# Optimization experiments

Hardware: AMD Instinct MI355X
Metric: run time of the kernel (lower is better)

The kernel has to match this reference:

```python
import math
import jax, jax.numpy as jnp
from jax import lax

D_MODEL = 1024
BATCH = 16
SEQ = 2048
DEPTH = 4

GRID_W = 64
CTX_LEN = 256
N_MIXERS = 4
KIND_POOL = 0
KIND_CONV = 1
KIND_MLA = 2
KIND_DIFF = 3
ATTN_KINDS = (KIND_MLA, KIND_DIFF)
Q_BLOCK = 128
ROPE_BASE = 10000.0
NORM_EPS = 1e-6
D_FF = 4 * D_MODEL
POOL_WINDOWS = (2, 4, 8, 16)
POOL_GROUP = D_MODEL // len(POOL_WINDOWS)
CONV_WIDTH = 3
MLA_HEADS = D_MODEL // 128
MLA_NOPE = 128
MLA_ROPE = 64
MLA_V = 128
MLA_Q_LORA = 3 * D_MODEL // 8
MLA_KV_LORA = D_MODEL // 4
MLA_SCALE = (MLA_NOPE + MLA_ROPE) ** -0.5
DIFF_HEADS = D_MODEL // 128
DIFF_HEAD_DIM = D_MODEL // (2 * DIFF_HEADS)
DIFF_SCALE = DIFF_HEAD_DIM ** -0.5


def rms_norm(x, g):
    xf = x.astype(jnp.float32)
    y = xf * lax.rsqrt(jnp.mean(xf * xf, axis=-1, keepdims=True) + NORM_EPS)
    return (y * g.astype(jnp.float32)).astype(x.dtype)


def modulate(h, shift, scale):
    return h * (1.0 + scale) + shift


def axial_rope_tables(rows, rot_dim):
    t = jnp.arange(rows * GRID_W)
    row = (t // GRID_W).astype(jnp.float32)
    col = (t % GRID_W).astype(jnp.float32)
    n = rot_dim // 2
    inv_freq = ROPE_BASE ** (-jnp.arange(0, n, 2, dtype=jnp.float32) / n)

    def table(pos):
        ang = pos[:, None] * inv_freq[None, :]
        ang = jnp.concatenate([ang, ang], axis=-1)
        return (jnp.cos(ang), jnp.sin(ang))

    return table(row) + table(col)


def _rotate(x, cos, sin):
    half = x.shape[-1] // 2
    x1, x2 = x[..., :half], x[..., half:]
    return x * cos + jnp.concatenate([-x2, x1], axis=-1) * sin


def apply_axial_rope(x, rope):
    cos_r, sin_r, cos_c, sin_c = rope
    extra = x.ndim - 3

    def bc(t):
        return t.reshape((1, t.shape[0]) + (1,) * extra + (t.shape[1],))

    n = x.shape[-1] // 2
    xf = x.astype(jnp.float32)
    out = jnp.concatenate([_rotate(xf[..., :n], bc(cos_r), bc(sin_r)),
                           _rotate(xf[..., n:], bc(cos_c), bc(sin_c))], axis=-1)
    return out.astype(x.dtype)


def sweep_query_blocks(fn, *qs):
    b, length = qs[0].shape[:2]
    nb = length // Q_BLOCK
    blocks = tuple(jnp.moveaxis(q.reshape((b, nb, Q_BLOCK) + q.shape[2:]), 1, 0) for q in qs)
    out = lax.map(lambda blk: fn(*blk), blocks)
    return jnp.moveaxis(out, 0, 1).reshape((b, length) + out.shape[3:])


def pool_mixer(h, w_grp, scale):
    b, length, _ = h.shape
    hf = h.astype(jnp.float32)
    cs = jnp.concatenate([jnp.zeros_like(hf[:, :1]), jnp.cumsum(hf, axis=1)], axis=1)
    t = jnp.arange(length)
    parts = []
    for g, w in enumerate(POOL_WINDOWS):
        lo = w // 2
        hi = w - 1 - lo
        start = jnp.clip(t - lo, 0, length)
        end = jnp.clip(t + hi + 1, 0, length)
        sl = slice(g * POOL_GROUP, (g + 1) * POOL_GROUP)
        csg = cs[..., sl]
        win_sum = jnp.take(csg, end, axis=1) - jnp.take(csg, start, axis=1)
        count = (end - start).astype(jnp.float32)[None, :, None]
        parts.append(win_sum / count - hf[..., sl])
    d = jnp.stack(parts, axis=2).astype(h.dtype)
    y = jnp.einsum('blgc,gcd->blgd', d, w_grp).reshape(b, length, D_MODEL)
    return y * scale


def short_conv_mixer(h, w_in, conv_w, w_out):
    length = h.shape[1]
    b_gate, c_gate, v = jnp.split(h @ w_in, 3, axis=-1)
    u = c_gate * v
    pad = CONV_WIDTH // 2
    up = jnp.pad(u, ((0, 0), (pad, pad), (0, 0)))
    z = up[:, 0:length] * conv_w[0]
    for k in range(1, CONV_WIDTH):
        z = z + up[:, k:k + length] * conv_w[k]
    return (b_gate * z) @ w_out


def mla_mixer(h, hc, w_down, g_q, g_kv, w_uq, w_ukv, w_o, rope, need_ctx):
    def parse_q(a_q, rot):
        cq = rms_norm(a_q, g_q)
        q = (cq @ w_uq).reshape(a_q.shape[:2] + (MLA_HEADS, MLA_NOPE + MLA_ROPE))
        qn, qr = q[..., :MLA_NOPE], q[..., MLA_NOPE:]
        if rot is not None:
            qr = apply_axial_rope(qr, rot)
        return qn, qr

    def parse_kv(a_kv, rot):
        ckv = rms_norm(a_kv[..., :MLA_KV_LORA], g_kv)
        kr = a_kv[..., MLA_KV_LORA:]
        if rot is not None:
            kr = apply_axial_rope(kr, rot)
        kv = (ckv @ w_ukv).reshape(a_kv.shape[:2] + (MLA_HEADS, MLA_NOPE + MLA_V))
        return kv[..., :MLA_NOPE], kr, kv[..., MLA_NOPE:]

    def attend(qn, qr, kn, kr, v):
        def blk(qn_b, qr_b):
            s = (jnp.einsum('bqhd,bkhd->bhqk', qn_b, kn, preferred_element_type=jnp.float32)
                 + jnp.einsum('bqhr,bkr->bhqk', qr_b, kr, preferred_element_type=jnp.float32)) * MLA_SCALE
            p = jax.nn.softmax(s, axis=-1).astype(v.dtype)
            return jnp.einsum('bhqk,bkhd->bqhd', p, v)
        o = sweep_query_blocks(blk, qn, qr)
        return o.reshape(o.shape[:2] + (MLA_HEADS * MLA_V,)) @ w_o

    a = h @ w_down
    qn, qr = parse_q(a[..., :MLA_Q_LORA], rope)
    kn, kr, v = parse_kv(a[..., MLA_Q_LORA:], rope)
    if need_ctx:
        ac = hc @ w_down
        qn_c, qr_c = parse_q(ac[..., :MLA_Q_LORA], None)
        kn_c, kr_c, v_c = parse_kv(ac[..., MLA_Q_LORA:], None)
    else:
        kn_c, kr_c, v_c = parse_kv(hc @ w_down[:, MLA_Q_LORA:], None)
    y = attend(qn, qr, jnp.concatenate([kn, kn_c], axis=1), jnp.concatenate([kr, kr_c], axis=1),
               jnp.concatenate([v, v_c], axis=1))
    yc = attend(qn_c, qr_c, kn_c, kr_c, v_c) if need_ctx else None
    return y, yc


def diff_mixer(h, hc, w_qkv, lam_vecs, g_subln, w_o, lam_init, rope, need_ctx):
    lv = lam_vecs.astype(jnp.float32)
    lam = jnp.exp(jnp.sum(lv[0] * lv[1])) - jnp.exp(jnp.sum(lv[2] * lv[3])) + lam_init

    def heads_qk(t):
        return t.reshape(t.shape[:2] + (DIFF_HEADS, 2, DIFF_HEAD_DIM))

    def heads_v(t):
        return t.reshape(t.shape[:2] + (DIFF_HEADS, 2 * DIFF_HEAD_DIM))

    def attend(q, k, v):
        def blk(q_b):
            s = jnp.einsum('bqhjd,bkhjd->bhjqk', q_b, k, preferred_element_type=jnp.float32) * DIFF_SCALE
            p = jax.nn.softmax(s, axis=-1)
            a = p[:, :, 0] - lam * p[:, :, 1]
            return jnp.einsum('bhqk,bkhd->bqhd', a.astype(v.dtype), v)
        o = sweep_query_blocks(blk, q)
        o = rms_norm(o, g_subln) * (1.0 - lam_init)
        return o.reshape(o.shape[:2] + (D_MODEL,)) @ w_o

    q, k, v = jnp.split(h @ w_qkv, 3, axis=-1)
    q = apply_axial_rope(heads_qk(q), rope)
    k = apply_axial_rope(heads_qk(k), rope)
    v = heads_v(v)
    if need_ctx:
        qc, kc, vc = jnp.split(hc @ w_qkv, 3, axis=-1)
        qc = heads_qk(qc)
    else:
        kc, vc = jnp.split(hc @ w_qkv[:, D_MODEL:], 2, axis=-1)
    kc, vc = heads_qk(kc), heads_v(vc)
    y = attend(q, jnp.concatenate([k, kc], axis=1), jnp.concatenate([v, vc], axis=1))
    yc = attend(qc, kc, vc) if need_ctx else None
    return y, yc


def sqrelu_mlp(h, w1, w2):
    return jnp.square(jax.nn.relu(h @ w1)) @ w2


def setup_inputs(seed: int = 0) -> dict:
    key = jax.random.key(seed)
    k = jax.random.split(key, 24)

    def nrm(i, shape, scale):
        return jax.random.normal(k[i], shape, jnp.float32) * scale

    n_pool = len(range(KIND_POOL, DEPTH, N_MIXERS))
    n_conv = len(range(KIND_CONV, DEPTH, N_MIXERS))
    n_mla = len(range(KIND_MLA, DEPTH, N_MIXERS))
    n_diff = len(range(KIND_DIFF, DEPTH, N_MIXERS))
    D = D_MODEL
    return dict(
        x=nrm(0, (BATCH, SEQ, D), 1.0),
        c=nrm(1, (BATCH, D), 1.0),
        ctx=nrm(2, (BATCH, CTX_LEN, D), 1.0),
        c_ctx=nrm(3, (D,), 1.0),
        ada_w=nrm(4, (DEPTH, D, 6 * D), 0.5 * D ** -0.5),
        ada_b=nrm(5, (DEPTH, 6 * D), 0.02),
        norm_g=1.0 + nrm(6, (DEPTH, 4, D), 0.05),
        ffn_w1=nrm(7, (DEPTH, D, D_FF), D ** -0.5),
        ffn_w2=nrm(8, (DEPTH, D_FF, D), D_FF ** -0.5),
        pool_w=nrm(9, (n_pool, len(POOL_WINDOWS), POOL_GROUP, POOL_GROUP), POOL_GROUP ** -0.5),
        pool_scale=1.0 + nrm(10, (n_pool, D), 0.1),
        conv_in_w=nrm(11, (n_conv, D, 3 * D), D ** -0.5),
        conv_w=nrm(12, (n_conv, CONV_WIDTH, D), CONV_WIDTH ** -0.5),
        conv_out_w=nrm(13, (n_conv, D, D), D ** -0.5),
        mla_w_down=nrm(14, (n_mla, D, MLA_Q_LORA + MLA_KV_LORA + MLA_ROPE), D ** -0.5),
        mla_g_q=1.0 + nrm(15, (n_mla, MLA_Q_LORA), 0.05),
        mla_g_kv=1.0 + nrm(16, (n_mla, MLA_KV_LORA), 0.05),
        mla_w_uq=nrm(17, (n_mla, MLA_Q_LORA, MLA_HEADS * (MLA_NOPE + MLA_ROPE)), MLA_Q_LORA ** -0.5),
        mla_w_ukv=nrm(18, (n_mla, MLA_KV_LORA, MLA_HEADS * (MLA_NOPE + MLA_V)), MLA_KV_LORA ** -0.5),
        mla_w_o=nrm(19, (n_mla, MLA_HEADS * MLA_V, D), (MLA_HEADS * MLA_V) ** -0.5),
        diff_w_qkv=nrm(20, (n_diff, D, 3 * D), D ** -0.5),
        diff_lambda=nrm(21, (n_diff, 4, DIFF_HEAD_DIM), 0.1),
        diff_g_subln=1.0 + nrm(22, (n_diff, 2 * DIFF_HEAD_DIM), 0.05),
        diff_w_o=nrm(23, (n_diff, D, D), D ** -0.5),
    )


def reference(x, c, ctx, c_ctx, ada_w, ada_b, norm_g, ffn_w1, ffn_w2, pool_w, pool_scale,
              conv_in_w, conv_w, conv_out_w, mla_w_down, mla_g_q, mla_g_kv, mla_w_uq, mla_w_ukv,
              mla_w_o, diff_w_qkv, diff_lambda, diff_g_subln, diff_w_o):
    rows = x.shape[1] // GRID_W
    rope_mla = axial_rope_tables(rows, MLA_ROPE)
    rope_diff = axial_rope_tables(rows, DIFF_HEAD_DIM)
    silu_c = jax.nn.silu(c)
    silu_cc = jax.nn.silu(c_ctx)
    xc = ctx
    for i in range(DEPTH):
        kind = i % N_MIXERS
        j = i // N_MIXERS
        ctx_out = i < DEPTH - 1
        ctx_in = ctx_out or kind in ATTN_KINDS
        sh_m, sc_m, gt_m, sh_f, sc_f, gt_f = jnp.split(
            (silu_c @ ada_w[i] + ada_b[i])[:, None, :], 6, axis=-1)
        h = modulate(rms_norm(x, norm_g[i, 0]), sh_m, sc_m)
        hc = None
        if ctx_in:
            mc = jnp.split(silu_cc @ ada_w[i] + ada_b[i], 6)
            hc = modulate(rms_norm(xc, norm_g[i, 0]), mc[0], mc[1])
        if kind == KIND_POOL:
            y = pool_mixer(h, pool_w[j], pool_scale[j])
            yc = pool_mixer(hc, pool_w[j], pool_scale[j]) if ctx_out else None
        elif kind == KIND_CONV:
            y = short_conv_mixer(h, conv_in_w[j], conv_w[j], conv_out_w[j])
            yc = short_conv_mixer(hc, conv_in_w[j], conv_w[j], conv_out_w[j]) if ctx_out else None
        elif kind == KIND_MLA:
            y, yc = mla_mixer(h, hc, mla_w_down[j], mla_g_q[j], mla_g_kv[j], mla_w_uq[j],
                              mla_w_ukv[j], mla_w_o[j], rope_mla, ctx_out)
        else:
            lam_init = 0.8 - 0.6 * math.exp(-0.3 * i)
            y, yc = diff_mixer(h, hc, diff_w_qkv[j], diff_lambda[j], diff_g_subln[j], diff_w_o[j],
                               lam_init, rope_diff, ctx_out)
        x = x + gt_m * rms_norm(y, norm_g[i, 1])
        hf = modulate(rms_norm(x, norm_g[i, 2]), sh_f, sc_f)
        x = x + gt_f * rms_norm(sqrelu_mlp(hf, ffn_w1[i], ffn_w2[i]), norm_g[i, 3])
        if ctx_out:
            xc = xc + mc[2] * rms_norm(yc, norm_g[i, 1])
            hcf = modulate(rms_norm(xc, norm_g[i, 2]), mc[3], mc[4])
# ... rest of the reference not shown
```

## Files before the change

### kernel.hip

```cpp
#include <hip/hip_runtime.h>
#include <hip/hip_cooperative_groups.h>
#include <cstdio>
#include <cstdint>
namespace cg = cooperative_groups;

#ifndef MK_ONE_LAUNCH
#define MK_ONE_LAUNCH 1
#endif

#define LAS __attribute__((address_space(3)))
typedef unsigned short bf16_t;
typedef short bf16x8 __attribute__((ext_vector_type(8)));
typedef short s16x4 __attribute__((ext_vector_type(4)));
typedef float f32x4 __attribute__((ext_vector_type(4)));
typedef float f32x16 __attribute__((ext_vector_type(16)));
typedef unsigned u32x4 __attribute__((ext_vector_type(4)));
typedef unsigned u32x2 __attribute__((ext_vector_type(2)));

constexpr int DM = 1024, NB = 16, SEQ = 2048, CTXL = 256, MLAT = NB * SEQ, MCTX = NB * CTXL, MALL = MLAT + MCTX;
constexpr float EPS = 1e-6f;
constexpr int NTHREADS = 512;
#ifndef MLA_NQL
#define MLA_NQL 4
#endif
constexpr int LDS_BYTES = (32768 + 49152 + 2048 + MLA_NQL * 8192) > 131072 ? (32768 + 49152 + 2048 + MLA_NQL * 8192) : 131072;

constexpr size_t WS_XC = 0;
constexpr size_t WS_H = WS_XC + (size_t)MCTX * DM * 4;
constexpr size_t WS_T1 = WS_H + (size_t)MALL * DM * 2;
constexpr size_t WS_W = WS_T1 + (size_t)MALL * 4096 * 2;
constexpr size_t W_ELTS = 45154304;
constexpr size_t WS_MOD = WS_W + W_ELTS * 2;
constexpr size_t WS_RS = WS_MOD + (size_t)4 * 17 * 6144 * 4;
constexpr size_t WS_ROPE = WS_RS + (size_t)MALL * 4;
constexpr size_t WS_SCR = WS_ROPE + 8192;
constexpr size_t WS_BAR = WS_SCR + (size_t)256 * 64 * 512 * 4;
constexpr size_t WS_END = WS_BAR + 256;
static_assert(WS_SCR % 256 == 0 && WS_MOD % 256 == 0 && WS_RS % 256 == 0 && WS_ROPE % 256 == 0, "align");
static_assert(WS_END <= 536870912ull, "workspace budget");
constexpr size_t W_FFN = 0;
constexpr size_t W_POOL = 33554432;
constexpr size_t W_CIN = W_POOL + 262144;
constexpr size_t W_COUT = W_CIN + 3145728;
constexpr size_t W_DOWN = W_COUT + 1048576;
constexpr size_t W_UQ = W_DOWN + 786432;
constexpr size_t W_UKV = W_UQ + 589824;
constexpr size_t W_MO = W_UKV + 524288;
constexpr size_t W_DQKV = W_MO + 1048576;
constexpr size_t W_DO = W_DQKV + 3145728;
static_assert(W_DO + 1048576 == W_ELTS, "weights");
constexpr size_t T_Q = 0;
constexpr size_t T_KV = T_Q + (size_t)MALL * 1536;
constexpr size_t T_CQ = T_KV + (size_t)MALL * 2048;
constexpr size_t T_KR = T_CQ + (size_t)MALL * 384;
constexpr size_t T_AB = T_KV;
static_assert(T_KR + (size_t)MALL * 64 <= (size_t)MALL * 4096, "arena");

struct Params {
    const float *x, *c, *ctx, *c_ctx, *ada_w, *ada_b, *norm_g, *ffn_w1, *ffn_w2, *pool_w, *pool_scale, *conv_in_w, *conv_w, *conv_out_w,
        *mla_w_down, *mla_g_q, *mla_g_kv, *mla_w_uq, *mla_w_ukv, *mla_w_o, *diff_w_qkv, *diff_lambda, *diff_g_subln, *diff_w_o;
    float* out; unsigned char* ws; int ph_lo, ph_hi;
};

__device__ __forceinline__ int tid_opaque() { int t = threadIdx.x; asm volatile("" : "+v"(t)); return t; }
__device__ __forceinline__ unsigned cvt_pk_bf16(float lo, float hi) { unsigned r; asm volatile("v_cvt_pk_bf16_f32 %0, %1, %2" : "=v"(r) : "v"(lo), "v"(hi)); return r; }
__device__ __forceinline__ float bf_lo(unsigned w) { return __uint_as_float(w << 16); }
__device__ __forceinline__ float bf_hi(unsigned w) { return __uint_as_float(w & 0xffff0000u); }
__device__ __forceinline__ float wave_sum(float v) {
#pragma unroll
    for (int o = 32; o >= 1; o >>= 1) v += __shfl_xor(v, o);
    return v;
}
__device__ __forceinline__ int modrow(int row) { return row < MLAT ? (row >> 11) : NB; }
__device__ __forceinline__ void load_bf4(const bf16_t* p, float* v) { const u32x2 w = *(const u32x2*)p; v[0] = bf_lo(w.x); v[1] = bf_hi(w.x); v[2] = bf_lo(w.y); v[3] = bf_hi(w.y); }
__device__ __forceinline__ void store_bf4(bf16_t* p, float a, float b, float c, float d) { u32x2 w; w.x = cvt_pk_bf16(a, b); w.y = cvt_pk_bf16(c, d); *(u32x2*)p = w; }

constexpr int BM = 256, BK = 64, HALF = 128, HTB = HALF * BK * 2;
__device__ __forceinline__ int lds_byte(int r, int c) { const int st = (r >> 4) * 2 + (c >> 5), rr = r & 15, cc = c & 31, ob = rr * 64 + cc * 2; return st * 1024 + (ob ^ (((ob >> 9) & 1) << 5)); }
__device__ __forceinline__ void stage_rc(int b, int& R, int& C) { const int st = b / 1024, sb = b % 1024, swz = sb ^ (((sb >> 9) & 1) << 5); R = (st >> 1) * 16 + swz / 64; C = (st & 1) * 32 + (swz % 64) / 2; }

struct Unit { int pm, pn, ks, nt; };
struct GemmP { const bf16_t* A; const bf16_t* Bt; int lda, ldb, K, nM, nN, a_pn_off, ksplit, a_tiled, rev, magicN; };
struct EpiP { bf16_t* O; int ldo; int mode; const float* colscale; const float* rope; bf16_t* Opart; };

__device__ __forceinline__ bool unit_next(const GemmP& g, int i, Unit& u) {
    const int nMf = g.ksplit > 1 ? 128 : g.nM;
    const int nwg = nMf * g.nN; const int L = i * (int)gridDim.x + (g.rev ? (int)gridDim.x - 1 - (int)blockIdx.x : (int)blockIdx.x);
    if (L >= nwg) {
        if (g.ksplit <= 1) return false;
        const int idx = L - nwg; if (idx >= (g.nM - nMf) * 16) return false;
        u.pm = nMf + (idx >> 4); const int r = idx & 15; u.pn = r >> 2; u.ks = r & 3; u.nt = g.K >> 8; return true;
    }
    int wgid = L; { const int q = nwg >> 3, xcd = wgid & 7, off = wgid >> 3; wgid = xcd * q + off; }
    const int w8 = wgid >> 3, gid = (w8 * g.magicN) >> 16, rem = wgid - gid * 8 * g.nN;
    u.pm = gid * 8 + (rem & 7); u.pn = rem >> 3; u.ks = -1; u.nt = g.K >> 6; return true;
}

__device__ __forceinline__ void epi_store(const f32x4 (&acc)[2][2][4][2], const Unit& u, int wr, int wc, int fr, int fq, const EpiP& e) {
    const int row0 = u.pm * BM + wr * 64 + fr;
    if (e.mode < 2) {
        const int col0 = u.pn * BM + wc * 32 + 8 * fq;
#pragma unroll
        for (int bj = 0; bj < 2; ++bj) {
            const int c = col0 + bj * HALF;
            f32x4 cs0 = {1.f, 1.f, 1.f, 1.f}, cs1 = {1.f, 1.f, 1.f, 1.f};
            if (e.mode == 0 && e.colscale) { cs0 = *(const f32x4*)(e.colscale + c); cs1 = *(const f32x4*)(e.colscale + c + 4); }
#pragma unroll
            for (int ai = 0; ai < 2; ++ai)
#pragma unroll
                for (int m = 0; m < 4; ++m) {
                    const int row = row0 + ai * HALF + m * 16;
                    f32x4 v0 = acc[ai][bj][m][0], v1 = acc[ai][bj][m][1];
                    if (e.mode == 1) {
#pragma unroll
                        for (int j = 0; j < 4; ++j) { const float a = fmaxf(v0[j], 0.f), b = fmaxf(v1[j], 0.f); v0[j] = a * a; v1[j] = b * b; }
                    } else { v0 *= cs0; v1 *= cs1; }
                    bf16_t* rowp = (u.ks < 0 ? e.O + (size_t)row * e.ldo : e.Opart + ((size_t)u.ks * MCTX + (row - MLAT)) * 1024) + c;
                    if (e.mode == 1)
                        rowp = (bf16_t*)((char*)e.O + ((size_t)(u.pm * 64 + u.pn * 4 + bj * 2 + (wc >> 1))) * 32768 + ai * 16384 + (((wr * 4 + m) * 2 + (wc & 1)) * 1024) + (fr * 4 + fq) * 16);
                    u32x4 w; w.x = cvt_pk_bf16(v0[0], v0[1]); w.y = cvt_pk_bf16(v0[2], v0[3]); w.z = cvt_pk_bf16(v1[0], v1[1]); w.w = cvt_pk_bf16(v1[2], v1[3]);
                    *(u32x4*)rowp = w;
                }
        }
        return;
    }
    const int col0 = u.pn * BM + wc * 32 + 4 * fq;
#pragma unroll
    for (int bj = 0; bj < 2; ++bj) {
        const int c = col0 + bj * HALF;
        int kind = 0;
        if (e.mode == 2) { if (c < 2048) kind = ((c >> 5) & 1) ? 2 : 1; }
        else { const int d = c % 192; if (d >= 128) kind = (d >= 160) ? 2 : 1; }
#pragma unroll
        for (int ai = 0; ai < 2; ++ai)
#pragma unroll
            for (int m = 0; m < 4; ++m) {
                const int row = row0 + ai * HALF + m * 16;
                f32x4 v0 = acc[ai][bj][m][0], v1 = acc[ai][bj][m][1];
                if (kind != 0 && row < MLAT) {
                    const int t = row & (SEQ - 1); const int pos = (kind == 1) ? (t >> 6) : (t & 63);
// ... 209 lines not shown
    _Pragma("unroll") for (int c_ = 0; c_ < KCH; ++c_) *(bf16x8*)(K_lds + (b) * SHM_K + kwo[c_]) = sr_[i].ks[c_]; } while (0)
#define RESC(al) do { if (__any((al) < 1.f)) { if (hi == 0) al_l[r32] = (al); asm volatile("s_waitcnt lgkmcnt(0)" ::: "memory"); \
    _Pragma("unroll") for (int d = 0; d < 4; ++d) _Pragma("unroll") for (int r = 0; r < 16; ++r) o[d][r] *= al_l[crow(r, hi)]; } } while (0)
#define QKT(P0, P1, KB) do { P0 = f32x16{}; P1 = f32x16{}; \
    _Pragma("unroll") for (int d0 = 0; d0 < ND0; ++d0) { \
      const bf16x8 b0 = *(const bf16x8*)((KB) + kb[d0 & 3] + (d0 >> 2) * 128); \
      const bf16x8 b1 = *(const bf16x8*)((KB) + kb[d0 & 3] + (d0 >> 2) * 128 + 32 * KP); \
      const bf16x8 qf = (d0 < NQR) ? qr[d0 < NQR ? d0 : 0] : *(const bf16x8*)(QL + (d0 - NQR) * 8192); \
      P0 = __builtin_amdgcn_mfma_f32_32x32x16_bf16(b0, qf, P0, 0, 0, 0); \
      P1 = __builtin_amdgcn_mfma_f32_32x32x16_bf16(b1, qf, P1, 0, 0, 0); } } while (0)
    f32x16 pA0, pA1, pB0, pB1; float mnA, mnB, alA, alB; bf16x8 pa0, pa1, pa2, pa3; const int NT = a.NT;
    constexpr int SE = 0, SO = SDEPTH - 1;
    SLOAD(SE, 0); asm volatile("s_waitcnt vmcnt(0)" ::: "memory"); SWRITE(0, SE); __syncthreads();
    QKT(pA0, pA1, K_lds); partialSM(pA0, pA1, m_reg, mnA, alA, a.C, a.thr);
    SLOAD(SO, 1); if (SDEPTH == 2 && 2 < NT) SLOAD(SE, 2);
    SWRITE(1, SO); __syncthreads();
    for (int j = 1; j + 1 < NT; j += 2) {
        SBAR(); QKT(pB0, pB1, K_lds + SHM_K);
        finishSM(pA0, pA1, alA, l_reg, pa0, pa1, pa2, pa3); SBAR();
        SLOAD(SO, j + SDEPTH); SBAR();
        pv_d0(o, vb0, pa0, pa1, pa2, pa3); partialSM(pB0, pB1, m_reg, mnB, alB, a.C, a.thr);
        __syncthreads(); SWRITE(0, SE);
        RESC(alB); __syncthreads();
        SBAR(); QKT(pA0, pA1, K_lds);
        finishSM(pB0, pB1, alB, l_reg, pa0, pa1, pa2, pa3); SBAR();
        if (SDEPTH == 1 || j + 3 < NT) SLOAD(SE, j + 1 + SDEPTH); SBAR();
        pv_d0(o, vb0 + SHM_V, pa0, pa1, pa2, pa3); partialSM(pA0, pA1, m_reg, mnA, alA, a.C, a.thr);
        __syncthreads(); SWRITE(1, SO);
        RESC(alA); __syncthreads();
    }
    SBAR(); QKT(pB0, pB1, K_lds + SHM_K);
    finishSM(pA0, pA1, alA, l_reg, pa0, pa1, pa2, pa3); SBAR();
    pv_d0(o, vb0, pa0, pa1, pa2, pa3); partialSM(pB0, pB1, m_reg, mnB, alB, a.C, a.thr);
    __syncthreads(); RESC(alB);
    finishSM(pB0, pB1, alB, l_reg, pa0, pa1, pa2, pa3); SBAR();
    pv_d0(o, vb0 + SHM_V, pa0, pa1, pa2, pa3);
    if (hi == 0) li_l[r32] = l_reg; asm volatile("s_waitcnt lgkmcnt(0)" ::: "memory");
#pragma unroll
    for (int r = 0; r < 16; ++r) { const float rl = __builtin_amdgcn_rcpf(li_l[crow(r, hi)]);
#pragma unroll
        for (int d = 0; d < 4; ++d) o[d][r] *= rl; }
    __syncthreads();
#undef KROW
#undef SLOAD
#undef SWRITE
#undef RESC
#undef QKT
}

__device__ __forceinline__ void phase_attn_mla(const Params& p, char* lds) {
    const bf16_t* T1 = (const bf16_t*)(p.ws + WS_T1); bf16_t* O = (bf16_t*)(p.ws + WS_H);
    const int tid = tid_opaque(), wid = tid >> 6, lane = tid & 63, r32 = lane & 31, hi = lane >> 5;
    const float scale = 0.07216878364870322f;
    for (int it = blockIdx.x; it < 1024 + 128; it += gridDim.x) {
        int b, h, row0; AttnArgs a;
        if (it < 1024) {
            int itm = it;
            if (gridDim.x == 256) { const int w = it & 255, rnd = it >> 8, xcd = w & 7, slot = w >> 3; itm = ((rnd * 32 + xcd * 4 + (slot >> 3)) << 3) | (slot & 7); }
            b = itm >> 6; h = (itm >> 3) & 7; const int qb = itm & 7; row0 = b * SEQ + qb * 256; a.nlat = 32; a.NT = 36; }
        else { const int i2 = it - 1024; b = i2 >> 3; h = i2 & 7; row0 = MLAT + b * CTXL; a.nlat = 0; a.NT = 4; }
        a.lat0 = b * SEQ; a.ctx0 = MLAT + b * CTXL;
        a.Q = T1 + T_Q + (size_t)row0 * 1536 + h * 192; a.ldq = 1536;
        a.Kn = T1 + T_KV + h * 256; a.ldk = 2048; a.Kr = T1 + T_KR; a.ldkr = 64;
        a.V = T1 + T_KV + h * 256 + 128; a.ldv = 2048;
        a.C = scale * 1.4426950408889634f; a.thr = 8.f / scale;
        f32x16 o[4];
        attn_core<192, 128, 1536, 2048, 64, 2048, MLA_NQL, 1>(a, lds, o);
        bf16_t* Ow = O + (size_t)(row0 + wid * 32 + 4 * hi) * 1024 + h * 128 + r32;
        asm volatile("" : "+v"(Ow));
#pragma unroll
        for (int r = 0; r < 16; ++r) { bf16_t* Or = Ow + (size_t)((r & 3) + 8 * (r >> 2)) * 1024;
#pragma unroll
            for (int d0 = 0; d0 < 4; ++d0) Or[d0 * 32] = (bf16_t)(cvt_pk_bf16(o[d0][r], 0.f) & 0xffffu); }
    }
}

__device__ __forceinline__ void phase_attn_diff(const Params& p, char* lds) {
    const bf16_t* T1 = (const bf16_t*)(p.ws + WS_T1); bf16_t* O = (bf16_t*)(p.ws + WS_H);
    const int tid = tid_opaque(), wid = tid >> 6, lane = tid & 63, r32 = lane & 31, hi = lane >> 5;
    float* scr0 = (float*)(p.ws + WS_SCR) + ((size_t)blockIdx.x * 512 + tid) * 64;
    const float scale = 0.125f;
    const float lam_init = 0.8f - 0.6f * 0.40656965974059917f;
    float lam;
    { const float* lv = p.diff_lambda; float s1 = 0.f, s2 = 0.f;
      for (int k = 0; k < 64; ++k) { s1 += lv[k] * lv[64 + k]; s2 += lv[128 + k] * lv[192 + k]; }
      lam = expf(s1) - expf(s2) + lam_init; }
    float gs[4];
#pragma unroll
    for (int d0 = 0; d0 < 4; ++d0) gs[d0] = p.diff_g_subln[d0 * 32 + r32] * (1.0f - lam_init);
    for (int it = blockIdx.x; it < 1024; it += gridDim.x) {
        int itm = it;
        if (gridDim.x == 256) { const int w = it & 255, rnd = it >> 8, xcd = w & 7, slot = w >> 3; itm = ((rnd * 32 + xcd * 4 + (slot >> 3)) << 3) | (slot & 7); }
        const int b = itm >> 6, h = (itm >> 3) & 7, qb = itm & 7, row0 = b * SEQ + qb * 256;
#pragma unroll 1
        for (int j = 0; j < 2; ++j) {
            AttnArgs a; a.nlat = 32; a.NT = 36; a.lat0 = b * SEQ; a.ctx0 = MLAT + b * CTXL;
            a.Q = T1 + (size_t)row0 * 3072 + h * 128 + j * 64; a.ldq = 3072;
            a.Kn = T1 + 1024 + h * 128 + j * 64; a.ldk = 3072; a.Kr = a.Kn; a.ldkr = 3072;
            a.V = T1 + 2048 + h * 128; a.ldv = 3072;
            a.C = scale * 1.4426950408889634f; a.thr = 8.f / scale;
            f32x16 o[4];
            attn_core<64, 64, 3072, 3072, 3072, 3072, 0, 2>(a, lds, o);
            float* scr = scr0; asm volatile("" : "+v"(scr));
            if (j == 0) {
#pragma unroll
                for (int r = 0; r < 16; ++r) { f32x4 t = {o[0][r], o[1][r], o[2][r], o[3][r]}; *(f32x4*)(scr + 4 * r) = t; }
            } else {
                bf16_t* Ow = O + (size_t)(row0 + wid * 32 + 4 * hi) * 1024 + h * 128 + r32;
                asm volatile("" : "+v"(Ow));
#pragma unroll
                for (int r = 0; r < 16; ++r) {
                    const f32x4 t = *(const f32x4*)(scr + 4 * r);
                    const float v0 = t[0] - lam * o[0][r], v1 = t[1] - lam * o[1][r], v2 = t[2] - lam * o[2][r], v3 = t[3] - lam * o[3][r];
                    float ss = v0 * v0 + v1 * v1 + v2 * v2 + v3 * v3;
#pragma unroll
                    for (int x = 16; x >= 1; x >>= 1) ss += __shfl_xor(ss, x);
                    const float rs = rsqrtf(ss * (1.0f / 128.0f) + EPS);
                    bf16_t* Or = Ow + (size_t)((r & 3) + 8 * (r >> 2)) * 1024;
                    Or[0] = (bf16_t)(cvt_pk_bf16(v0 * rs * gs[0], 0.f) & 0xffffu); Or[32] = (bf16_t)(cvt_pk_bf16(v1 * rs * gs[1], 0.f) & 0xffffu);
                    Or[64] = (bf16_t)(cvt_pk_bf16(v2 * rs * gs[2], 0.f) & 0xffffu); Or[96] = (bf16_t)(cvt_pk_bf16(v3 * rs * gs[3], 0.f) & 0xffffu);
                }
            }
        }
    }
}

__device__ __forceinline__ const float* xin_row(const Params& p, int row, bool from_input) {
    if (from_input) return row < MLAT ? p.x + (size_t)row * DM : p.ctx + (size_t)(row - MLAT) * DM;
    return row < MLAT ? p.out + (size_t)row * DM : (const float*)(p.ws + WS_XC) + (size_t)(row - MLAT) * DM;
}
__device__ __forceinline__ float* xout_row(const Params& p, int row) {
    return row < MLAT ? p.out + (size_t)row * DM : (float*)(p.ws + WS_XC) + (size_t)(row - MLAT) * DM;
}

__device__ __forceinline__ void phase_rn(const Params& p, int layer, int stage, const bf16_t* Y, int nrows, int npart) {
    const int tid = tid_opaque(), wid = tid >> 6, lane = tid & 63;
    const float* MOD = (const float*)(p.ws + WS_MOD); bf16_t* H = (bf16_t*)(p.ws + WS_H);
    const int gate_c = stage == 0 ? 2 : 5;
    const float* gA = p.norm_g + (layer * 4 + (stage == 0 ? 1 : 3)) * DM;
    const bool has_next = !(layer == 3 && stage == 1);
    const int nl = stage == 0 ? layer : layer + 1;
    const float* gB = p.norm_g + ((has_next ? nl : 0) * 4 + (stage == 0 ? 2 : 0)) * DM;
    const int sh_c = stage == 0 ? 3 : 0, sc_c = stage == 0 ? 4 : 1;
    const bool from_input = (layer == 0 && stage == 0);
    for (int row = (blockIdx.x * 8 + wid) * 2; row < nrows; row += gridDim.x * 16) {
        const int mr = modrow(row);
        const float* xi = xin_row(p, row, from_input); float* xo = xout_row(p, row);
        const bool lat = row < MLAT, xin_bf = lat && !from_input, xout_bf = lat && has_next;
        bf16_t* xb = (bf16_t*)p.out + (size_t)(lat ? row : 0) * 2048;
        const bf16_t* y = Y + (size_t)row * DM;
        const float* mg = MOD + ((size_t)layer * 17 + mr) * 6144 + gate_c * DM;
        u32x2 yw[2][4]; f32x4 xx[2][4], gg[4], gt[4];
#pragma unroll
        for (int q = 0; q < 2; ++q)
#pragma unroll
            for (int i = 0; i < 4; ++i) { yw[q][i] = *(const u32x2*)(y + q * DM + i * 256 + lane * 4); if (xin_bf) { float t4[4]; load_bf4(xb + q * 2048 + i * 256 + lane * 4, t4); xx[q][i] = (f32x4){t4[0], t4[1], t4[2], t4[3]}; } else xx[q][i] = *(const f32x4*)(xi + q * DM + i * 256 + lane * 4); }
#pragma unroll
        for (int i = 0; i < 4; ++i) { gg[i] = *(const f32x4*)(gA + i * 256 + lane * 4); gt[i] = *(const f32x4*)(mg + i * 256 + lane * 4); }
        float yv[2][16]; float ss[2] = {0.f, 0.f};
#pragma unroll
        for (int q = 0; q < 2; ++q)
#pragma unroll
            for (int i = 0; i < 4; ++i) { yv[q][4 * i] = bf_lo(yw[q][i].x); yv[q][4 * i + 1] = bf_hi(yw[q][i].x); yv[q][4 * i + 2] = bf_lo(yw[q][i].y); yv[q][4 * i + 3] = bf_hi(yw[q][i].y); }
        if (npart > 1 && row >= MLAT) {
            const bf16_t* yp = (const bf16_t*)(p.ws + WS_SCR) + (size_t)(row - MLAT) * DM;
#pragma unroll
            for (int q = 0; q < 2; ++q)
#pragma unroll
                for (int i = 0; i < 4; ++i) { float a4[4] = {0.f, 0.f, 0.f, 0.f};
                    for (int k = 0; k < npart; ++k) { float t4[4]; load_bf4(yp + (size_t)k * MCTX * DM + q * DM + i * 256 + lane * 4, t4); a4[0] += t4[0]; a4[1] += t4[1]; a4[2] += t4[2]; a4[3] += t4[3]; }
                    yv[q][4 * i] = a4[0]; yv[q][4 * i + 1] = a4[1]; yv[q][4 * i + 2] = a4[2]; yv[q][4 * i + 3] = a4[3]; }
        }
#pragma unroll
        for (int q = 0; q < 2; ++q)
#pragma unroll
            for (int i = 0; i < 16; ++i) ss[q] += yv[q][i] * yv[q][i];
#pragma unroll
        for (int o = 32; o >= 1; o >>= 1) { ss[0] += __shfl_xor(ss[0], o); ss[1] += __shfl_xor(ss[1], o); }
        float ss2[2] = {0.f, 0.f};
#pragma unroll
        for (int q = 0; q < 2; ++q) { const float r1 = rsqrtf(ss[q] * (1.0f / DM) + EPS);
#pragma unroll
            for (int i = 0; i < 4; ++i) { f32x4 xn;
#pragma unroll
                for (int j = 0; j < 4; ++j) { xn[j] = xx[q][i][j] + gt[i][j] * (yv[q][4 * i + j] * r1 * gg[i][j]); ss2[q] += xn[j] * xn[j]; }
                xx[q][i] = xn; if (xout_bf) store_bf4(xb + q * 2048 + i * 256 + lane * 4, xn[0], xn[1], xn[2], xn[3]); else *(f32x4*)(xo + q * DM + i * 256 + lane * 4) = xn; } }
        if (has_next) {
            const float* msh = MOD + ((size_t)nl * 17 + mr) * 6144 + sh_c * DM; const float* msc = MOD + ((size_t)nl * 17 + mr) * 6144 + sc_c * DM;
            f32x4 gb[4], sh[4], sc[4];
#pragma unroll
            for (int i = 0; i < 4; ++i) { gb[i] = *(const f32x4*)(gB + i * 256 + lane * 4); sh[i] = *(const f32x4*)(msh + i * 256 + lane * 4); sc[i] = *(const f32x4*)(msc + i * 256 + lane * 4); }
#pragma unroll
            for (int o = 32; o >= 1; o >>= 1) { ss2[0] += __shfl_xor(ss2[0], o); ss2[1] += __shfl_xor(ss2[1], o); }
#pragma unroll
            for (int q = 0; q < 2; ++q) { const float r2 = rsqrtf(ss2[q] * (1.0f / DM) + EPS);
#pragma unroll
                for (int i = 0; i < 4; ++i) { float hv[4];
#pragma unroll
                    for (int j = 0; j < 4; ++j) hv[j] = (xx[q][i][j] * r2 * gb[i][j]) * (1.0f + sc[i][j]) + sh[i][j];
                    store_bf4(H + (size_t)(row + q) * DM + i * 256 + lane * 4, hv[0], hv[1], hv[2], hv[3]); } }
        }
    }
}

template <int I> __device__ __forceinline__ void poold_group(const float* xb, const float* RSs, int t0, int len, int lane, const float* g0, const float* msc, bf16_t* Hrow0) {
    constexpr int W = 2 << I, LO = W / 2, HI = W - 1 - LO, NR = 8 + W - 1;
    const int col = I * 256 + lane * 4;
    f32x4 xs[NR];
#pragma unroll
    for (int k = 0; k < NR; ++k) { const int tt = t0 - LO + k; const bool ok = (tt >= 0 && tt < len); const int tc = ok ? tt : t0;
        const f32x4 xx = *(const f32x4*)(xb + (size_t)tc * DM + col); const float rs = ok ? RSs[tc] : 0.f; xs[k] = xx * rs; }
    const f32x4 gg = *(const f32x4*)(g0 + col), sc = *(const f32x4*)(msc + col);
    f32x4 gm;
#pragma unroll
    for (int j = 0; j < 4; ++j) gm[j] = gg[j] * (1.0f + sc[j]);
    f32x4 S = xs[0];
#pragma unroll
    for (int k = 1; k < W; ++k) S += xs[k];
#pragma unroll
    for (int r = 0; r < 8; ++r) {
        const int t = t0 + r; const int ta = max(t - LO, 0), tb = min(t + HI + 1, len); const float inv = 1.0f / (float)(tb - ta);
        const f32x4 d = (S * inv - xs[r + LO]) * gm;
        store_bf4(Hrow0 + (size_t)r * DM + col, d[0], d[1], d[2], d[3]);
        if (r < 7) S += xs[r + W] - xs[r];
    }
}
__device__ __forceinline__ void phase_poold(const Params& p) {
    const int tid = tid_opaque(), wid = tid >> 6, lane = tid & 63;
    const float* MOD = (const float*)(p.ws + WS_MOD); const float* RS = (const float*)(p.ws + WS_RS); bf16_t* H = (bf16_t*)(p.ws + WS_H);
    const float* g0 = p.norm_g;
    for (int row = (blockIdx.x * 8 + wid) * 8; row < MALL; row += gridDim.x * 64) {
        const int mr = modrow(row);
        const int s0 = row < MLAT ? (row & ~(SEQ - 1)) : MLAT + ((row - MLAT) & ~(CTXL - 1)); const int len = row < MLAT ? SEQ : CTXL; const int t0 = row - s0;
        const float* xb = row < MLAT ? p.x + (size_t)s0 * DM : p.ctx + (size_t)(s0 - MLAT) * DM;
        const float* msc = MOD + ((size_t)0 * 17 + mr) * 6144 + 1 * DM;
        bf16_t* Hr = H + (size_t)row * DM;
        poold_group<0>(xb, RS + s0, t0, len, lane, g0, msc, Hr);
        poold_group<1>(xb, RS + s0, t0, len, lane, g0, msc, Hr);
        poold_group<2>(xb, RS + s0, t0, len, lane, g0, msc, Hr);
// ... 138 lines not shown
#pragma unroll
              for (int i = 0; i < 4; ++i) xx[q][i] = *(const f32x4*)(xi + q * DM + i * 256 + lane * 4);
          float ss[4] = {0.f, 0.f, 0.f, 0.f};
#pragma unroll
          for (int q = 0; q < 4; ++q)
#pragma unroll
              for (int i = 0; i < 4; ++i) ss[q] += xx[q][i][0] * xx[q][i][0] + xx[q][i][1] * xx[q][i][1] + xx[q][i][2] * xx[q][i][2] + xx[q][i][3] * xx[q][i][3];
#pragma unroll
          for (int o = 32; o >= 1; o >>= 1) { ss[0] += __shfl_xor(ss[0], o); ss[1] += __shfl_xor(ss[1], o); ss[2] += __shfl_xor(ss[2], o); ss[3] += __shfl_xor(ss[3], o); }
          if (lane < 4) RS[row + lane] = rsqrtf((lane == 0 ? ss[0] : lane == 1 ? ss[1] : lane == 2 ? ss[2] : ss[3]) * (1.0f / DM) + EPS); } }
    bf16_t* W = (bf16_t*)(p.ws + WS_W);
    int rot = 96;
    for (int l = 0; l < 4; ++l) {
        conv_wt(p.ffn_w1 + (size_t)l * 1024 * 4096, 1024, 4096, 4096, W + W_FFN + (size_t)l * 8388608, fl, rot); rot += 1024;
        conv_wt(p.ffn_w2 + (size_t)l * 4096 * 1024, 4096, 1024, 1024, W + W_FFN + (size_t)l * 8388608 + 4194304, fl, rot); rot += 1024;
    }
    for (int g = 0; g < 4; ++g) { conv_wt(p.pool_w + (size_t)g * 65536, 256, 256, 256, W + W_POOL + (size_t)g * 65536, fl, rot); rot += 16; }
    conv_wt(p.conv_in_w, 1024, 3072, 3072, W + W_CIN, fl, rot); rot += 768;
    conv_wt(p.conv_out_w, 1024, 1024, 1024, W + W_COUT, fl, rot); rot += 256;
    conv_wt(p.mla_w_down, 1024, 704, 768, W + W_DOWN, fl, rot); rot += 192;
    conv_wt(p.mla_w_uq, 384, 1536, 1536, W + W_UQ, fl, rot); rot += 144;
    conv_wt(p.mla_w_ukv, 256, 2048, 2048, W + W_UKV, fl, rot); rot += 128;
    conv_wt(p.mla_w_o, 1024, 1024, 1024, W + W_MO, fl, rot); rot += 256;
    conv_wt(p.diff_w_qkv, 1024, 3072, 3072, W + W_DQKV, fl, rot); rot += 768;
    conv_wt(p.diff_w_o, 1024, 1024, 1024, W + W_DO, fl, rot);
}

__device__ __forceinline__ void grid_barrier(unsigned* cnt, unsigned target) {
    asm volatile("s_waitcnt vmcnt(0) lgkmcnt(0)" ::: "memory");
    __syncthreads();
    if (threadIdx.x < 64) {
        if (threadIdx.x == 0) {
            __builtin_amdgcn_fence(__ATOMIC_RELEASE, "agent");
            asm volatile("s_waitcnt vmcnt(0)" ::: "memory");
            __hip_atomic_fetch_add(cnt, 1u, __ATOMIC_RELAXED, __HIP_MEMORY_SCOPE_AGENT);
            while (__hip_atomic_load(cnt, __ATOMIC_RELAXED, __HIP_MEMORY_SCOPE_AGENT) < target) __builtin_amdgcn_s_sleep(1);
        }
        __builtin_amdgcn_fence(__ATOMIC_ACQUIRE, "agent");
        asm volatile("s_waitcnt vmcnt(0)" ::: "memory");
    }
    __syncthreads();
}

enum { T_PREP = 0, T_POOLD, T_GEMM, T_RN, T_CONV, T_MLAPREP, T_ATTN_MLA, T_ATTN_DIFF };
constexpr int N_PHASES = 31;

__global__ void __launch_bounds__(NTHREADS, 2) mk_fwd(Params p_arg) {
    extern __shared__ __attribute__((aligned(16))) unsigned char shm[];
    LAS unsigned char* ldsl = (LAS unsigned char*)shm; char* ldsg = (char*)shm;
    const int ph_lo = p_arg.ph_lo, ph_hi = p_arg.ph_hi; unsigned char* const wsb = p_arg.ws;
    bf16_t* H = (bf16_t*)(wsb + WS_H); bf16_t* T1 = (bf16_t*)(wsb + WS_T1); const bf16_t* W = (const bf16_t*)(wsb + WS_W);
    const float* rope = (const float*)(wsb + WS_ROPE);
    unsigned nbar = 0; unsigned* barcnt = (unsigned*)(wsb + WS_BAR);
    for (int ph = ph_lo; ph < ph_hi; ++ph) {
        const Params* pp = (const Params*)__builtin_amdgcn_kernarg_segment_ptr(); asm volatile("" : "+s"(pp));
        const Params& p = *pp;
        int type = T_GEMM, sync = 1, layer = 0, stage = 0, nrows = MALL, npart = 1; const bf16_t* Y = T1;
        GemmP g; g.A = H; g.Bt = W; g.lda = 1024; g.ldb = 1024; g.K = 1024; g.nM = 144; g.nN = 4; g.a_pn_off = 0; g.ksplit = 1; g.a_tiled = 0; g.rev = 0; g.magicN = 16384;
        EpiP e; e.O = T1; e.ldo = 1024; e.mode = 0; e.colscale = nullptr; e.rope = rope; e.Opart = (bf16_t*)(wsb + WS_SCR);
        switch (ph) {
        case 0: type = T_PREP; break;
        case 1: type = T_POOLD; break;
        case 2: g.Bt = W + W_POOL; g.ldb = 256; g.K = 256; g.a_pn_off = 256; e.colscale = p.pool_scale; break;
        case 3: type = T_RN; layer = 0; stage = 0; Y = T1; break;
        case 4: case 11: case 21: case 28: { const int l = ph == 4 ? 0 : ph == 11 ? 1 : ph == 21 ? 2 : 3;
            g.Bt = W + W_FFN + (size_t)l * 8388608; g.nN = 16; g.magicN = 4096; g.nM = l == 3 ? 128 : 144; e.ldo = 4096; e.mode = 1; } break;
        case 5: case 12: case 22: case 29: { const int l = ph == 5 ? 0 : ph == 12 ? 1 : ph == 22 ? 2 : 3;
            g.A = T1; g.lda = 4096; g.Bt = W + W_FFN + (size_t)l * 8388608 + 4194304; g.ldb = 4096; g.K = 4096; g.nM = l == 3 ? 128 : 144; g.ksplit = l == 3 ? 1 : 4; g.a_tiled = 1; e.O = H; } break;
        case 6: type = T_RN; layer = 0; stage = 1; Y = H; npart = 4; break;
        case 7: g.Bt = W + W_CIN; g.nN = 12; g.magicN = 5462; e.ldo = 3072; break;
        case 8: type = T_CONV; break;
        case 9: g.Bt = W + W_COUT; g.ksplit = 4; break;
        case 10: type = T_RN; layer = 1; stage = 0; Y = T1; npart = 4; break;
        case 13: type = T_RN; layer = 1; stage = 1; Y = H; npart = 4; break;
        case 14: g.Bt = W + W_DOWN; g.nN = 3; g.magicN = 21846; e.O = T1 + T_AB; e.ldo = 768; break;
        case 15: type = T_MLAPREP; break;
        case 16: g.A = T1 + T_CQ; g.lda = 384; g.Bt = W + W_UQ; g.ldb = 384; g.K = 384; g.nN = 6; g.magicN = 10923; e.O = T1 + T_Q; e.ldo = 1536; e.mode = 3; break;
        case 17: sync = 0; g.rev = 1; g.A = H; g.lda = 256; g.Bt = W + W_UKV; g.ldb = 256; g.K = 256; g.nN = 8; g.magicN = 8192; e.O = T1 + T_KV; e.ldo = 2048; break;
        case 18: type = T_ATTN_MLA; break;
        case 19: g.Bt = W + W_MO; g.ksplit = 4; break;
        case 20: type = T_RN; layer = 2; stage = 0; Y = T1; npart = 4; break;
        case 23: type = T_RN; layer = 2; stage = 1; Y = H; npart = 4; break;
        case 24: g.Bt = W + W_DQKV; g.nN = 12; g.magicN = 5462; e.ldo = 3072; e.mode = 2; break;
        case 25: type = T_ATTN_DIFF; break;
        case 26: g.Bt = W + W_DO; g.nM = 128; break;
        case 27: type = T_RN; layer = 3; stage = 0; Y = T1; nrows = MLAT; break;
        case 30: type = T_RN; layer = 3; stage = 1; Y = H; nrows = MLAT; break;
        default: break;
        }
        if (ph > ph_lo && sync) { if (ph_hi > N_PHASES) cg::this_grid().sync(); else { ++nbar; grid_barrier(barcnt, nbar * gridDim.x); } }
#ifdef REPEAT_MASK
        for (int rep_ = 0; rep_ < (((REPEAT_MASK) >> ph) & 1 ? 2 : 1); ++rep_) {
        if (rep_) cg::this_grid().sync();
#endif
        switch (type) {
#ifndef PH_MASK
#define PH_MASK 0xff
#endif
#if PH_MASK & 1
        case T_PREP: phase_prep(p, ldsg); break;
#endif
#if PH_MASK & 2
        case T_POOLD: phase_poold(p); break;
#endif
#if PH_MASK & 4
        case T_GEMM: gemm_phase(ldsl, g, e); break;
#endif
#if PH_MASK & 8
        case T_RN: phase_rn(p, layer, stage, Y, nrows, npart); break;
#endif
#if PH_MASK & 16
        case T_CONV: phase_conv(p); break;
#endif
#if PH_MASK & 32
        case T_MLAPREP: phase_mlaprep(p); break;
#endif
#if PH_MASK & 64
        case T_ATTN_MLA: phase_attn_mla(p, ldsg); break;
#endif
#if PH_MASK & 128
        case T_ATTN_DIFF: phase_attn_diff(p, ldsg); break;
#endif
        }
#ifdef REPEAT_MASK
        }
#endif
    }
}

extern "C" void kernel_launch(void* const* d_in, const int* in_sizes, int n_in, void* d_out, int out_size, void* d_ws, size_t ws_size, hipStream_t stream) {
    static int grid = 0;
    if (grid == 0) {
        if (n_in != 24 || out_size != MLAT * DM || ws_size < WS_END) { fprintf(stderr, "kernel_launch: unexpected shapes (n_in %d out %d ws %zu need %zu)\n", n_in, out_size, ws_size, (size_t)WS_END); grid = -1; return; }
        if (hipFuncSetAttribute((const void*)mk_fwd, hipFuncAttributeMaxDynamicSharedMemorySize, LDS_BYTES) != hipSuccess) { fprintf(stderr, "kernel_launch: hipFuncSetAttribute failed\n"); grid = -1; return; }
        int dev = 0, cus = 0, per_cu = 0;
        (void)hipGetDevice(&dev); (void)hipDeviceGetAttribute(&cus, hipDeviceAttributeMultiprocessorCount, dev);
        (void)hipOccupancyMaxActiveBlocksPerMultiprocessor(&per_cu, (const void*)mk_fwd, NTHREADS, LDS_BYTES);
        if (per_cu < 1) { fprintf(stderr, "kernel_launch: occupancy query says %d blocks per CU\n", per_cu); per_cu = 1; }
        (void)hipGetLastError();
        grid = cus * 1;
        if (grid > 256) grid = 256;
    }
    if (grid < 0) return;
    Params p{};
    const float** pp = (const float**)&p;
    for (int i = 0; i < 24; ++i) pp[i] = (const float*)d_in[i];
    p.out = (float*)d_out; p.ws = (unsigned char*)d_ws;
#if MK_ONE_LAUNCH
    (void)hipMemsetAsync((char*)d_ws + WS_BAR, 0, 256, stream);
    p.ph_lo = 0; p.ph_hi = N_PHASES;
    void* args[] = {&p};
    hipError_t e = hipLaunchCooperativeKernel((const void*)mk_fwd, dim3(grid), dim3(NTHREADS), args, LDS_BYTES, stream);
    if (e != hipSuccess) fprintf(stderr, "cooperative launch failed: %s (grid %d)\n", hipGetErrorString(e), grid);
#else
    for (int ph = 0; ph < N_PHASES; ++ph) {
        p.ph_lo = ph; p.ph_hi = ph + 1;
        hipLaunchKernelGGL(mk_fwd, dim3(grid), dim3(NTHREADS), LDS_BYTES, stream, p);
    }
#endif
}
```

Before: 5.627 ms.

## Remap workgroup ids by actual XCD placement via runtime census

After: 5.616 ms. No clear change (-0.2%).

```diff
diff --git a/kernel.hip b/kernel.hip
--- a/kernel.hip
+++ b/kernel.hip
@@ -35,7 +35,7 @@
 constexpr size_t WS_ROPE = WS_RS + (size_t)MALL * 4;
 constexpr size_t WS_SCR = WS_ROPE + 8192;
 constexpr size_t WS_BAR = WS_SCR + (size_t)256 * 64 * 512 * 4;
-constexpr size_t WS_END = WS_BAR + 256;
+constexpr size_t WS_END = WS_BAR + 256 + 8 * 256;
 static_assert(WS_SCR % 256 == 0 && WS_MOD % 256 == 0 && WS_RS % 256 == 0 && WS_ROPE % 256 == 0, "align");
 static_assert(WS_END <= 536870912ull, "workspace budget");
 constexpr size_t W_FFN = 0;
@@ -62,6 +62,7 @@
     float* out; unsigned char* ws; int ph_lo, ph_hi;
 };
 
+__device__ __forceinline__ int vwg() { extern __shared__ __attribute__((aligned(16))) unsigned char shm_[]; return __builtin_amdgcn_readfirstlane(*(const LAS int*)((LAS unsigned char*)shm_ + LDS_BYTES)); }
 __device__ __forceinline__ int tid_opaque() { int t = threadIdx.x; asm volatile("" : "+v"(t)); return t; }
 __device__ __forceinline__ unsigned cvt_pk_bf16(float lo, float hi) { unsigned r; asm volatile("v_cvt_pk_bf16_f32 %0, %1, %2" : "=v"(r) : "v"(lo), "v"(hi)); return r; }
 __device__ __forceinline__ float bf_lo(unsigned w) { return __uint_as_float(w << 16); }
@@ -85,7 +86,7 @@
 
 __device__ __forceinline__ bool unit_next(const GemmP& g, int i, Unit& u) {
     const int nMf = g.ksplit > 1 ? 128 : g.nM;
-    const int nwg = nMf * g.nN; const int L = i * (int)gridDim.x + (g.rev ? (int)gridDim.x - 1 - (int)blockIdx.x : (int)blockIdx.x);
+    const int nwg = nMf * g.nN; const int vb = vwg(); const int L = i * (int)gridDim.x + (g.rev ? (int)gridDim.x - 1 - vb : vb);
     if (L >= nwg) {
         if (g.ksplit <= 1) return false;
         const int idx = L - nwg; if (idx >= (g.nM - nMf) * 16) return false;
@@ -401,7 +402,7 @@
     const bf16_t* T1 = (const bf16_t*)(p.ws + WS_T1); bf16_t* O = (bf16_t*)(p.ws + WS_H);
     const int tid = tid_opaque(), wid = tid >> 6, lane = tid & 63, r32 = lane & 31, hi = lane >> 5;
     const float scale = 0.07216878364870322f;
-    for (int it = blockIdx.x; it < 1024 + 128; it += gridDim.x) {
+    for (int it = vwg(); it < 1024 + 128; it += gridDim.x) {
         int b, h, row0; AttnArgs a;
         if (it < 1024) {
             int itm = it;
@@ -437,7 +438,7 @@
     float gs[4];
 #pragma unroll
     for (int d0 = 0; d0 < 4; ++d0) gs[d0] = p.diff_g_subln[d0 * 32 + r32] * (1.0f - lam_init);
-    for (int it = blockIdx.x; it < 1024; it += gridDim.x) {
+    for (int it = vwg(); it < 1024; it += gridDim.x) {
         int itm = it;
         if (gridDim.x == 256) { const int w = it & 255, rnd = it >> 8, xcd = w & 7, slot = w >> 3; itm = ((rnd * 32 + xcd * 4 + (slot >> 3)) << 3) | (slot & 7); }
         const int b = itm >> 6, h = (itm >> 3) & 7, qb = itm & 7, row0 = b * SEQ + qb * 256;
@@ -495,15 +496,13 @@
     for (int row = (blockIdx.x * 8 + wid) * 2; row < nrows; row += gridDim.x * 16) {
         const int mr = modrow(row);
         const float* xi = xin_row(p, row, from_input); float* xo = xout_row(p, row);
-        const bool lat = row < MLAT, xin_bf = lat && !from_input, xout_bf = lat && has_next;
-        bf16_t* xb = (bf16_t*)p.out + (size_t)(lat ? row : 0) * 2048;
         const bf16_t* y = Y + (size_t)row * DM;
         const float* mg = MOD + ((size_t)layer * 17 + mr) * 6144 + gate_c * DM;
         u32x2 yw[2][4]; f32x4 xx[2][4], gg[4], gt[4];
 #pragma unroll
         for (int q = 0; q < 2; ++q)
 #pragma unroll
-            for (int i = 0; i < 4; ++i) { yw[q][i] = *(const u32x2*)(y + q * DM + i * 256 + lane * 4); if (xin_bf) { float t4[4]; load_bf4(xb + q * 2048 + i * 256 + lane * 4, t4); xx[q][i] = (f32x4){t4[0], t4[1], t4[2], t4[3]}; } else xx[q][i] = *(const f32x4*)(xi + q * DM + i * 256 + lane * 4); }
+            for (int i = 0; i < 4; ++i) { yw[q][i] = *(const u32x2*)(y + q * DM + i * 256 + lane * 4); xx[q][i] = *(const f32x4*)(xi + q * DM + i * 256 + lane * 4); }
 #pragma unroll
         for (int i = 0; i < 4; ++i) { gg[i] = *(const f32x4*)(gA + i * 256 + lane * 4); gt[i] = *(const f32x4*)(mg + i * 256 + lane * 4); }
         float yv[2][16]; float ss[2] = {0.f, 0.f};
@@ -533,7 +532,7 @@
             for (int i = 0; i < 4; ++i) { f32x4 xn;
 #pragma unroll
                 for (int j = 0; j < 4; ++j) { xn[j] = xx[q][i][j] + gt[i][j] * (yv[q][4 * i + j] * r1 * gg[i][j]); ss2[q] += xn[j] * xn[j]; }
-                xx[q][i] = xn; if (xout_bf) store_bf4(xb + q * 2048 + i * 256 + lane * 4, xn[0], xn[1], xn[2], xn[3]); else *(f32x4*)(xo + q * DM + i * 256 + lane * 4) = xn; } }
+                xx[q][i] = xn; *(f32x4*)(xo + q * DM + i * 256 + lane * 4) = xn; } }
         if (has_next) {
             const float* msh = MOD + ((size_t)nl * 17 + mr) * 6144 + sh_c * DM; const float* msc = MOD + ((size_t)nl * 17 + mr) * 6144 + sc_c * DM;
             f32x4 gb[4], sh[4], sc[4];
@@ -778,6 +777,17 @@
     bf16_t* H = (bf16_t*)(wsb + WS_H); bf16_t* T1 = (bf16_t*)(wsb + WS_T1); const bf16_t* W = (const bf16_t*)(wsb + WS_W);
     const float* rope = (const float*)(wsb + WS_ROPE);
     unsigned nbar = 0; unsigned* barcnt = (unsigned*)(wsb + WS_BAR);
+    if (ph_hi - ph_lo > 1) {
+        LAS int* vslot = (LAS int*)(ldsl + LDS_BYTES);
+        unsigned* census = barcnt + 64;
+        int xcc = 0, slot = 0;
+        if (threadIdx.x == 0) { xcc = (int)(__builtin_amdgcn_s_getreg((3 << 11) | 20) & 0xFu) & 7; slot = (int)__hip_atomic_fetch_add(census + 64 * xcc, 1u, __ATOMIC_RELAXED, __HIP_MEMORY_SCOPE_AGENT); }
+        ++nbar; grid_barrier(barcnt, nbar * gridDim.x);
+        if (threadIdx.x == 0) { bool ok = (gridDim.x & 7) == 0;
+            for (int j = 0; j < 8; ++j) ok = ok && (__hip_atomic_load(census + 64 * j, __ATOMIC_RELAXED, __HIP_MEMORY_SCOPE_AGENT) == gridDim.x / 8);
+            vslot[0] = ok ? slot * 8 + xcc : (int)blockIdx.x; }
+        __syncthreads();
+    } else { if (threadIdx.x == 0) *(LAS int*)(ldsl + LDS_BYTES) = (int)blockIdx.x; __syncthreads(); }
     for (int ph = ph_lo; ph < ph_hi; ++ph) {
         const Params* pp = (const Params*)__builtin_amdgcn_kernarg_segment_ptr(); asm volatile("" : "+s"(pp));
         const Params& p = *pp;
@@ -858,10 +868,10 @@
     static int grid = 0;
     if (grid == 0) {
         if (n_in != 24 || out_size != MLAT * DM || ws_size < WS_END) { fprintf(stderr, "kernel_launch: unexpected shapes (n_in %d out %d ws %zu need %zu)\n", n_in, out_size, ws_size, (size_t)WS_END); grid = -1; return; }
-        if (hipFuncSetAttribute((const void*)mk_fwd, hipFuncAttributeMaxDynamicSharedMemorySize, LDS_BYTES) != hipSuccess) { fprintf(stderr, "kernel_launch: hipFuncSetAttribute failed\n"); grid = -1; return; }
+        if (hipFuncSetAttribute((const void*)mk_fwd, hipFuncAttributeMaxDynamicSharedMemorySize, LDS_BYTES + 16) != hipSuccess) { fprintf(stderr, "kernel_launch: hipFuncSetAttribute failed\n"); grid = -1; return; }
         int dev = 0, cus = 0, per_cu = 0;
         (void)hipGetDevice(&dev); (void)hipDeviceGetAttribute(&cus, hipDeviceAttributeMultiprocessorCount, dev);
-        (void)hipOccupancyMaxActiveBlocksPerMultiprocessor(&per_cu, (const void*)mk_fwd, NTHREADS, LDS_BYTES);
+        (void)hipOccupancyMaxActiveBlocksPerMultiprocessor(&per_cu, (const void*)mk_fwd, NTHREADS, LDS_BYTES + 16);
         if (per_cu < 1) { fprintf(stderr, "kernel_launch: occupancy query says %d blocks per CU\n", per_cu); per_cu = 1; }
         (void)hipGetLastError();
         grid = cus * 1;
@@ -873,15 +883,15 @@
     for (int i = 0; i < 24; ++i) pp[i] = (const float*)d_in[i];
     p.out = (float*)d_out; p.ws = (unsigned char*)d_ws;
 #if MK_ONE_LAUNCH
-    (void)hipMemsetAsync((char*)d_ws + WS_BAR, 0, 256, stream);
+    (void)hipMemsetAsync((char*)d_ws + WS_BAR, 0, 256 + 8 * 256, stream);
     p.ph_lo = 0; p.ph_hi = N_PHASES;
     void* args[] = {&p};
-    hipError_t e = hipLaunchCooperativeKernel((const void*)mk_fwd, dim3(grid), dim3(NTHREADS), args, LDS_BYTES, stream);
+    hipError_t e = hipLaunchCooperativeKernel((const void*)mk_fwd, dim3(grid), dim3(NTHREADS), args, LDS_BYTES + 16, stream);
     if (e != hipSuccess) fprintf(stderr, "cooperative launch failed: %s (grid %d)\n", hipGetErrorString(e), grid);
 #else
     for (int ph = 0; ph < N_PHASES; ++ph) {
         p.ph_lo = ph; p.ph_hi = ph + 1;
-        hipLaunchKernelGGL(mk_fwd, dim3(grid), dim3(NTHREADS), LDS_BYTES, stream, p);
-    }
-#endif
-}
+        hipLaunchKernelGGL(mk_fwd, dim3(grid), dim3(NTHREADS), LDS_BYTES + 16, stream, p);
+    }
+#endif
+}
```
